# Kernel tuning notes

Measured on AMD Instinct MI355X. Metric: run time of the kernel, lower is better.

Reference implementation:

```python
"""Hybrid decoder trunk: 2 layers of parallel head groups (differential attention | causal multi-scale pooling) + SwiGLU FFN.

Inputs:
  x          (BATCH, SEQ, D_MODEL)            residual-stream input
  norm1_g    (DEPTH, D_MODEL)                 pre-mixer RMSNorm gains
  w_in       (DEPTH, D_MODEL, IN_WIDTH)       single combined input projection [q | k | v | pool]
  lam_qk     (DEPTH, 4, DIFF_HEAD_DIM)        lambda re-parameterisation vectors (q1, k1, q2, k2)
  subln_g    (DEPTH, DIFF_V_DIM)              per-head RMSNorm gain of differential attention
  pool_w     (DEPTH, N_POOL_GROUPS, C, C)     per-group linear map of the pooling mixer
  pool_scale (DEPTH, POOL_WIDTH)              per-channel scale of the pooling mixer
  w_out      (DEPTH, MIX_WIDTH, D_MODEL)      single output projection over concatenated head groups
  norm2_g    (DEPTH, D_MODEL)                 pre-FFN RMSNorm gains
  w_gate, w_up (DEPTH, D_MODEL, D_FF); w_down (DEPTH, D_FF, D_MODEL)  SwiGLU FFN
  final_g    (D_MODEL,)                       final RMSNorm gain
Output: (BATCH, SEQ, D_MODEL)
"""
import math
import jax, jax.numpy as jnp
from jax import lax

D_MODEL = 1024
BATCH = 8
SEQ = 2048
DEPTH = 2

MIX_WIDTH = D_MODEL
ATTN_WIDTH = MIX_WIDTH // 2
POOL_WIDTH = MIX_WIDTH - ATTN_WIDTH
N_DIFF_HEADS = 4
DIFF_HEAD_DIM = ATTN_WIDTH // N_DIFF_HEADS // 2
DIFF_V_DIM = 2 * DIFF_HEAD_DIM
POOL_WINDOWS = (2, 4, 8, 16)
N_POOL_GROUPS = len(POOL_WINDOWS)
POOL_GROUP_DIM = POOL_WIDTH // N_POOL_GROUPS
IN_WIDTH = 3 * ATTN_WIDTH + POOL_WIDTH
FF_MULTIPLE = 256
D_FF = ((8 * D_MODEL + 3 * FF_MULTIPLE - 1) // (3 * FF_MULTIPLE)) * FF_MULTIPLE
Q_BLOCK = 128
NORM_EPS = 1e-5


def rms_norm(x, g):
    xf = x.astype(jnp.float32)
    y = xf * lax.rsqrt(jnp.mean(xf * xf, axis=-1, keepdims=True) + NORM_EPS)
    return (y * g.astype(jnp.float32)).astype(x.dtype)


def lambda_init(layer):
    return 0.8 - 0.6 * math.exp(-0.3 * layer)


def diff_attention(q, k, v, lam):
    """q, k: (B, S, H, 2, d); v: (B, S, H, 2d); lam: scalar f32.
    Causal (softmax(q1 k1^T) - lam * softmax(q2 k2^T)) v, swept over 128-query blocks
    against the causal key prefix. Returns (B, S, H, 2d)."""
    seq = q.shape[1]
    scale = DIFF_HEAD_DIM ** -0.5
    q1 = jnp.transpose(q[:, :, :, 0, :], (0, 2, 1, 3)) * scale
    q2 = jnp.transpose(q[:, :, :, 1, :], (0, 2, 1, 3)) * scale
    k1 = jnp.transpose(k[:, :, :, 0, :], (0, 2, 1, 3))
    k2 = jnp.transpose(k[:, :, :, 1, :], (0, 2, 1, 3))
    vh = jnp.transpose(v, (0, 2, 1, 3)).astype(jnp.float32)
    outs = []
    for blk in range(seq // Q_BLOCK):
        start = blk * Q_BLOCK
        end = start + Q_BLOCK
        mask = jnp.arange(end)[None, :] <= (start + jnp.arange(Q_BLOCK))[:, None]
        s1 = jnp.einsum('bhqd,bhkd->bhqk', q1[:, :, start:end], k1[:, :, :end]).astype(jnp.float32)
        s2 = jnp.einsum('bhqd,bhkd->bhqk', q2[:, :, start:end], k2[:, :, :end]).astype(jnp.float32)
        s1 = jnp.where(mask, s1, -jnp.inf)
        s2 = jnp.where(mask, s2, -jnp.inf)
        attn = jax.nn.softmax(s1, axis=-1) - lam * jax.nn.softmax(s2, axis=-1)
        outs.append(jnp.einsum('bhqk,bhkv->bhqv', attn, vh[:, :, :end]))
    o = jnp.concatenate(outs, axis=2)
    return jnp.transpose(o, (0, 2, 1, 3)).astype(v.dtype)


def causal_multiscale_pool(u, pool_w, pool_scale):
    """u: (B, S, POOL_WIDTH). Group g: trailing mean over POOL_WINDOWS[g] positions
    (cumulative-sum form, count clipped at the sequence start) minus the token,
    then per-group linear map; finally per-channel scale."""
    seq = u.shape[1]
    pos_count = (jnp.arange(seq) + 1)[None, :, None]
    ys = []
    for g, w in enumerate(POOL_WINDOWS):
        ug = u[..., g * POOL_GROUP_DIM:(g + 1) * POOL_GROUP_DIM].astype(jnp.float32)
        cs = jnp.cumsum(ug, axis=1)
        prev = jnp.pad(cs, ((0, 0), (w, 0), (0, 0)))[:, :seq]
        count = jnp.minimum(pos_count, w).astype(jnp.float32)
        resid = (cs - prev) / count - ug
        ys.append(jnp.einsum('bsc,cd->bsd', resid, pool_w[g].astype(jnp.float32)))
    y = jnp.concatenate(ys, axis=-1) * pool_scale.astype(jnp.float32)
    return y.astype(u.dtype)


def setup_inputs(seed: int = 0) -> dict:
    key = jax.random.key(seed)
    ks = jax.random.split(key, 14)
    f32 = jnp.float32
    def nrm(k, shape, fan_in):
        return jax.random.normal(k, shape, f32) * (fan_in ** -0.5)
    def gain(k, shape):
        return 1.0 + 0.02 * jax.random.normal(k, shape, f32)
    return {
        "x": jax.random.normal(ks[0], (BATCH, SEQ, D_MODEL), f32),
        "norm1_g": gain(ks[1], (DEPTH, D_MODEL)),
        "w_in": nrm(ks[2], (DEPTH, D_MODEL, IN_WIDTH), D_MODEL),
        "lam_qk": 0.1 * jax.random.normal(ks[3], (DEPTH, 4, DIFF_HEAD_DIM), f32),
        "subln_g": gain(ks[4], (DEPTH, DIFF_V_DIM)),
        "pool_w": nrm(ks[5], (DEPTH, N_POOL_GROUPS, POOL_GROUP_DIM, POOL_GROUP_DIM), POOL_GROUP_DIM),
        "pool_scale": gain(ks[6], (DEPTH, POOL_WIDTH)),
        "w_out": nrm(ks[7], (DEPTH, MIX_WIDTH, D_MODEL), MIX_WIDTH),
        "norm2_g": gain(ks[8], (DEPTH, D_MODEL)),
        "w_gate": nrm(ks[9], (DEPTH, D_MODEL, D_FF), D_MODEL),
        "w_up": nrm(ks[10], (DEPTH, D_MODEL, D_FF), D_MODEL),
        "w_down": nrm(ks[11], (DEPTH, D_FF, D_MODEL), D_FF),
        "final_g": gain(ks[12], (D_MODEL,)),
    }


def reference(x, norm1_g, w_in, lam_qk, subln_g, pool_w, pool_scale, w_out,
              norm2_g, w_gate, w_up, w_down, final_g):
    bsz, seq, _ = x.shape
    for layer in range(DEPTH):
        lam0 = lambda_init(layer)
        h = rms_norm(x, norm1_g[layer])
        proj = jnp.einsum('bsd,de->bse', h, w_in[layer])
        q = proj[..., :ATTN_WIDTH].reshape(bsz, seq, N_DIFF_HEADS, 2, DIFF_HEAD_DIM)
        k = proj[..., ATTN_WIDTH:2 * ATTN_WIDTH].reshape(bsz, seq, N_DIFF_HEADS, 2, DIFF_HEAD_DIM)
        v = proj[..., 2 * ATTN_WIDTH:3 * ATTN_WIDTH].reshape(bsz, seq, N_DIFF_HEADS, DIFF_V_DIM)
        u = proj[..., 3 * ATTN_WIDTH:]
        lq = lam_qk[layer].astype(jnp.float32)
        lam = (jnp.exp(jnp.sum(lq[0] * lq[1])) - jnp.exp(jnp.sum(lq[2] * lq[3])) + lam0)
        a = diff_attention(q, k, v, lam)
        a = (rms_norm(a, subln_g[layer]) * (1.0 - lam0)).reshape(bsz, seq, ATTN_WIDTH)
        p = causal_multiscale_pool(u, pool_w[layer], pool_scale[layer])
        mixed = jnp.concatenate([a, p], axis=-1)
        x = x + jnp.einsum('bse,ed->bsd', mixed, w_out[layer])
        h2 = rms_norm(x, norm2_g[layer])
        gate = jnp.einsum('bsd,df->bsf', h2, w_gate[layer])
        up = jnp.einsum('bsd,df->bsf', h2, w_up[layer])
        x = x + jnp.einsum('bsf,fd->bsd', jax.nn.silu(gate) * up, w_down[layer])
    return rms_norm(x, final_g)
```

## Files before the change

kernel.hip:

```cpp
#include <hip/hip_runtime.h>
#include <cstdio>
#include <cstdint>
#include <cmath>

constexpr int BATCH = 8, SEQ = 2048, DM = 1024, DEPTH = 2, M = BATCH * SEQ;
constexpr int NH = 4, DV = 128, ATTW = 512, INW = 2048, DFF = 2816, NGU = 2 * DFF;
constexpr float EPS = 1e-5f;
constexpr float C2 = 0.125f * 1.4426950408889634f;
constexpr float LAM0_0 = 0.2f, LAM0_1 = 0.35550906759096926f;
constexpr int NSSQ = 16;

#define MK_ONE_LAUNCH 1
#define MK_NAIVE_MASK 0u
namespace pg8 {
#define PG8_LAS __attribute__((address_space(3)))
typedef unsigned short bf16_t;
typedef short bf16x8 __attribute__((ext_vector_type(8)));
typedef float f32x4 __attribute__((ext_vector_type(4)));
typedef unsigned u32x4 __attribute__((ext_vector_type(4)));
constexpr int BM = 256, BK = 64, HALF = 128, HTB = HALF * BK * 2  , STAGE_BYTES = 8 * HTB, NXCD = 8, WGM = 8;

__host__ __device__ __forceinline__ int lds_byte(int r, int c) { const int st = (r >> 4) * 2 + (c >> 5), rr = r & 15, cc = c & 31, ob = rr * 64 + cc * 2; return st * 1024 + (ob ^ (((ob >> 9) & 1) << 5)); }
__host__ __device__ __forceinline__ void stage_rc(int b, int& R, int& C) { const int st = b / 1024, sb = b % 1024, swz = sb ^ (((sb >> 9) & 1) << 5); R = (st >> 1) * 16 + swz / 64; C = (st & 1) * 32 + (swz % 64) / 2; }
__host__ __device__ __forceinline__ int perm32(int rho) { const int n = rho >> 4, i = rho & 15; return 8 * (i >> 2) + 4 * n + (i & 3); }
// ... 62 lines not shown
        f32x4 gv[2][2];
#pragma unroll
        for (int bj = 0; bj < 2; ++bj)
#pragma unroll
            for (int n = 0; n < 2; ++n) gv[bj][n] = XB ? *(const f32x4*)(gain + col0 + bj * HALF + 4 * n) : (f32x4){0.f, 0.f, 0.f, 0.f};
#pragma unroll
        for (int ai = 0; ai < 2; ++ai)
#pragma unroll
            for (int m = 0; m < 4; ++m) { const int row = row0 + ai * HALF + m * 16; const size_t off = (size_t)row * DM + col0; float ss = 0.f;
#pragma unroll
                for (int bj = 0; bj < 2; ++bj) { f32x4 x0 = *(const f32x4*)(base + off + bj * HALF), x1 = *(const f32x4*)(base + off + bj * HALF + 4);
                    x0 += acc[ai][bj][m][0]; x1 += acc[ai][bj][m][1];
                    *(f32x4*)(out + off + bj * HALF) = x0; *(f32x4*)(out + off + bj * HALF + 4) = x1;
                    ss += ((x0[0] * x0[0] + x0[1] * x0[1]) + (x0[2] * x0[2] + x0[3] * x0[3])) + ((x1[0] * x1[0] + x1[1] * x1[1]) + (x1[2] * x1[2] + x1[3] * x1[3]));
                    if (XB) { const f32x4 y0 = x0 * gv[bj][0], y1 = x1 * gv[bj][1];
                        u32x4 w; w.x = cvt_pk_bf16(y0[0], y0[1]); w.y = cvt_pk_bf16(y0[2], y0[3]); w.z = cvt_pk_bf16(y1[0], y1[1]); w.w = cvt_pk_bf16(y1[2], y1[3]);
                        *(u32x4*)(XB + off + bj * HALF) = w; } }
                ss += __shfl_xor(ss, 16); ss += __shfl_xor(ss, 32);
                if (fq == 0) SSQ[(size_t)row * NSSQ + 4 * u.pn + wc] = ss;
                asm volatile("" ::: "memory"); }
    }
};

template <class Epi, class Sched, bool ALIGN_EPI = false, bool SP2 = false>
__device__ __forceinline__ void gemm_phase(PG8_LAS unsigned char* lds, const Gemm g, const Sched& S, const Epi& E) {
    int tid_o = threadIdx.x; asm volatile("" : "+v"(tid_o));
    const int tid = tid_o, wid = __builtin_amdgcn_readfirstlane(tid >> 6), lane = tid & 63, wr = wid >> 2, wc = wid & 3, fr = lane & 15, fq = lane >> 4;
    const int K = g.K, nt = K / BK;
    unsigned voffA[2], voffB[2];
#pragma unroll
    for (int i = 0; i < 2; ++i) { int R, C; stage_rc(tid * 16 + i * 8192, R, C); const int Rb = Epi::PERM ? ((R & ~31) + perm32(R & 31)) : R;
        voffA[i] = (unsigned)(R * K + C) * 2u; voffB[i] = (unsigned)(Rb * K + C) * 2u; }
    const size_t kstep = (size_t)(BK * 2);
    const size_t hstep = (size_t)HALF * K * 2;
    const size_t tstep = 2 * hstep;
    const unsigned ldsw = (unsigned)wid * 1024u;
    const int aoff = lds_byte(wr * 64 + fr, fq * 8), boff = lds_byte(wc * 32 + fr, fq * 8);
#define PG8_SA(b, h) (((b) * 2 + (h)) * HTB)
#define PG8_SB(b, h) ((4 + (b) * 2 + (h)) * HTB)
#define PG8_STAGE(bufoff, gbase, voff) do { _Pragma("unroll") for (int _i = 0; _i < 2; ++_i) \
        __builtin_amdgcn_global_load_lds((const unsigned*)((const char*)(gbase) + (voff)[_i]), (PG8_LAS unsigned*)(lds + (bufoff) + ldsw + _i * 8192), 16, 0, 0); } while (0)
#define PG8_LDA(dst, b, h) do { _Pragma("unroll") for (int m = 0; m < 4; ++m) _Pragma("unroll") for (int k = 0; k < 2; ++k) dst[m][k] = *(const PG8_LAS bf16x8*)(lds + PG8_SA(b, h) + aoff + m * 2048 + k * 1024); } while (0)
#define PG8_LDB(dst, b, h) do { _Pragma("unroll") for (int n = 0; n < 2; ++n) _Pragma("unroll") for (int k = 0; k < 2; ++k) dst[n][k] = *(const PG8_LAS bf16x8*)(lds + PG8_SB(b, h) + boff + n * 2048 + k * 1024); } while (0)
#define PG8_MMA(ai, bj, At, Bt) do { __builtin_amdgcn_s_setprio(1); _Pragma("unroll") for (int m = 0; m < 4; ++m) _Pragma("unroll") for (int n = 0; n < 2; ++n) _Pragma("unroll") for (int k = 0; k < 2; ++k) \
        acc[ai][bj][m][n] = __builtin_amdgcn_mfma_f32_16x16x32_bf16(Bt[n][k], At[m][k], acc[ai][bj][m][n], 0, 0, 0); __builtin_amdgcn_s_setprio(0); } while (0)
#define PG8_WAIT_V(n) asm volatile("s_waitcnt vmcnt(" #n ")" ::: "memory")
#define PG8_WAIT_L(n) asm volatile("s_waitcnt lgkmcnt(" #n ")" ::: "memory")
#define PG8_BAR __builtin_amdgcn_s_barrier()
#define PG8_SCHED __builtin_amdgcn_sched_barrier(0)
    Unit cur, nxt; int ui = 0;
    if (!S.next(0, cur)) return;
    f32x4 acc[2][2][4][2];
#pragma unroll
    for (int a = 0; a < 2; ++a)
#pragma unroll
        for (int b = 0; b < 2; ++b)
#pragma unroll
            for (int m = 0; m < 4; ++m)
#pragma unroll
                for (int n = 0; n < 2; ++n) acc[a][b][m][n] = (f32x4){0.f, 0.f, 0.f, 0.f};
    bf16x8 At[4][2], B0[2][2], B1[2][2];
    const char* cA = (const char*)g.A + (size_t)cur.pm * tstep; const char* cB = (const char*)g.Bt + (size_t)cur.pn * tstep;
    S.a_ready(cur);
    if constexpr (SP2) {
        PG8_STAGE(PG8_SB(0, 0), cB, voffB); PG8_STAGE(PG8_SB(0, 1), cB + hstep, voffB); PG8_STAGE(PG8_SA(0, 0), cA, voffA); PG8_STAGE(PG8_SA(0, 1), cA + hstep, voffA);
        if (wr == 1) PG8_BAR;
        PG8_WAIT_V(2); PG8_BAR;
        PG8_STAGE(PG8_SB(1, 0), cB + kstep, voffB); PG8_STAGE(PG8_SA(1, 0), cA + kstep, voffA); PG8_STAGE(PG8_SB(1, 1), cB + hstep + kstep, voffB);
        PG8_WAIT_V(6); PG8_BAR;
    } else {
        PG8_STAGE(PG8_SB(0, 0), cB, voffB); PG8_STAGE(PG8_SA(0, 0), cA, voffA); PG8_STAGE(PG8_SB(0, 1), cB + hstep, voffB); PG8_STAGE(PG8_SA(0, 1), cA + hstep, voffA);
        if (wr == 1) PG8_BAR;
        PG8_WAIT_V(4); PG8_BAR;
        PG8_STAGE(PG8_SB(1, 0), cB + kstep, voffB); PG8_STAGE(PG8_SA(1, 0), cA + kstep, voffA); PG8_STAGE(PG8_SB(1, 1), cB + hstep + kstep, voffB);
        PG8_WAIT_V(6); PG8_BAR;
    }
    for (;;) {
        const bool has_next = S.next(ui + 1, nxt);
        const char* nA = has_next ? (const char*)g.A + (size_t)nxt.pm * tstep : cA; const char* nB = has_next ? (const char*)g.Bt + (size_t)nxt.pn * tstep : cB;
        for (int t = 0; t < nt; t += 2) {
            const bool last = (t == nt - 2);
            const char* a1 = cA + (size_t)(t + 1) * kstep;
            const char* a2 = last ? nA : cA + (size_t)(t + 2) * kstep; const char* b2 = last ? nB : cB + (size_t)(t + 2) * kstep;
            const char* a3 = a2 + kstep; const char* b3 = b2 + kstep;
            if (last && has_next) S.a_ready(nxt);
            if constexpr (SP2) {
            PG8_LDB(B0, 0, 0); PG8_LDB(B1, 0, 1); PG8_SCHED; PG8_LDA(At, 0, 0); PG8_STAGE(PG8_SA(1, 1), a1 + hstep, voffA);
            PG8_WAIT_V(8); PG8_WAIT_L(0); PG8_BAR; PG8_MMA(0, 0, At, B0); PG8_MMA(0, 1, At, B1); PG8_BAR; PG8_SCHED;
            PG8_LDA(At, 0, 1); PG8_STAGE(PG8_SB(0, 0), b2, voffB); PG8_STAGE(PG8_SB(0, 1), b2 + hstep, voffB); PG8_STAGE(PG8_SA(0, 0), a2, voffA);
            PG8_WAIT_V(8); PG8_WAIT_L(0); PG8_BAR; PG8_MMA(1, 0, At, B0); PG8_MMA(1, 1, At, B1); PG8_BAR; PG8_SCHED;
            PG8_LDB(B0, 1, 0); PG8_LDB(B1, 1, 1); PG8_SCHED; PG8_LDA(At, 1, 0); PG8_STAGE(PG8_SA(0, 1), a2 + hstep, voffA);
            PG8_WAIT_V(8); PG8_WAIT_L(0); PG8_BAR; PG8_MMA(0, 0, At, B0); PG8_MMA(0, 1, At, B1); PG8_BAR; PG8_SCHED;
            PG8_LDA(At, 1, 1); PG8_STAGE(PG8_SB(1, 0), b3, voffB); PG8_STAGE(PG8_SB(1, 1), b3 + hstep, voffB); PG8_STAGE(PG8_SA(1, 0), a3, voffA);
            PG8_WAIT_V(8); PG8_WAIT_L(0); PG8_BAR; PG8_MMA(1, 0, At, B0); PG8_MMA(1, 1, At, B1); PG8_BAR; PG8_SCHED;
            } else {
            PG8_LDB(B0, 0, 0); PG8_SCHED; PG8_LDA(At, 0, 0); PG8_STAGE(PG8_SA(1, 1), a1 + hstep, voffA);
            PG8_WAIT_L(8); PG8_BAR; PG8_WAIT_L(0); PG8_MMA(0, 0, At, B0); PG8_BAR; PG8_SCHED;
            PG8_LDB(B1, 0, 1); PG8_STAGE(PG8_SB(0, 0), b2, voffB);
            PG8_BAR; PG8_WAIT_L(0); PG8_MMA(0, 1, At, B1); PG8_BAR;
            PG8_LDA(At, 0, 1); PG8_STAGE(PG8_SA(0, 0), a2, voffA);
            PG8_BAR; PG8_WAIT_L(0); PG8_MMA(1, 0, At, B0); PG8_BAR; PG8_SCHED;
            PG8_STAGE(PG8_SB(0, 1), b2 + hstep, voffB);
            PG8_WAIT_V(6); PG8_BAR; PG8_MMA(1, 1, At, B1); PG8_BAR;
            PG8_LDB(B0, 1, 0); PG8_SCHED; PG8_LDA(At, 1, 0); PG8_STAGE(PG8_SA(0, 1), a2 + hstep, voffA);
            PG8_WAIT_L(8); PG8_BAR; PG8_WAIT_L(0); PG8_MMA(0, 0, At, B0); PG8_BAR; PG8_SCHED;
            PG8_LDB(B1, 1, 1); PG8_STAGE(PG8_SB(1, 0), b3, voffB);
            PG8_BAR; PG8_WAIT_L(0); PG8_MMA(0, 1, At, B1); PG8_BAR;
            PG8_LDA(At, 1, 1); PG8_STAGE(PG8_SA(1, 0), a3, voffA);
            PG8_BAR; PG8_WAIT_L(0); PG8_MMA(1, 0, At, B0); PG8_BAR; PG8_SCHED;
            PG8_STAGE(PG8_SB(1, 1), b3 + hstep, voffB);
            PG8_WAIT_V(6); PG8_BAR; PG8_MMA(1, 1, At, B1); PG8_BAR;
            }
        }
        if constexpr (ALIGN_EPI) { if (wr == 0) PG8_BAR; }
        if constexpr (!Epi::AFTER_DRAIN) { E(acc, cur, wr, wc, fr, fq); S.done(cur); }
        if (!has_next) break;
#pragma unroll
        for (int a = 0; a < 2; ++a)
#pragma unroll
            for (int b = 0; b < 2; ++b)
#pragma unroll
                for (int m = 0; m < 4; ++m)
#pragma unroll
                    for (int n = 0; n < 2; ++n) acc[a][b][m][n] = (f32x4){0.f, 0.f, 0.f, 0.f};
        cur = nxt; cA = nA; cB = nB; ++ui;
        if constexpr (ALIGN_EPI) { if (wr == 1) PG8_BAR; }
    }
    PG8_WAIT_V(0);
    if constexpr (!ALIGN_EPI) { if (wr == 0) PG8_BAR; }
    PG8_BAR;
    if constexpr (Epi::AFTER_DRAIN) { E.fused(acc, cur, wr, wc, fr, fq, lds, wid, lane); S.done(cur); }
#undef PG8_SA
#undef PG8_SB
#undef PG8_STAGE
#undef PG8_LDA
#undef PG8_LDB
#undef PG8_MMA
#undef PG8_WAIT_V
#undef PG8_WAIT_L
#undef PG8_BAR
#undef PG8_SCHED
}
}
namespace dattn {
typedef unsigned short bf16_t;
typedef short bf16x8 __attribute__((ext_vector_type(8)));
typedef short s16x4 __attribute__((ext_vector_type(4)));
typedef float f32x16 __attribute__((ext_vector_type(16)));
typedef float f32x4 __attribute__((ext_vector_type(4)));
typedef unsigned u32x4 __attribute__((ext_vector_type(4)));
typedef short v4i16_t __attribute__((ext_vector_type(4)));
#define DA_LAS __attribute__((address_space(3)))
typedef DA_LAS const char* lds_cptr;
constexpr int QB = 128, KVBLK = 64, PITCH = INW, NSLOT = 3, SLOTB = 16384;
constexpr int LDS_K = 0, LDS_V = NSLOT * SLOTB, LDS_WS = 2 * NSLOT * SLOTB, LDS_BYTES = LDS_WS + 8 * 256;
constexpr int LDS_XCH = 0;
constexpr float THR = 6.0f;
__device__ __forceinline__ int crow(int r, int hi) { return (r & 3) + 8 * (r >> 2) + 4 * hi; }
__device__ __forceinline__ void glds16(const void* gsrc, unsigned lds_dst) { unsigned keep;
    asm volatile("s_mov_b32 %0, m0\n\ts_mov_b32 m0, %2\n\ts_nop 0\n\tglobal_load_lds_dwordx4 %1, off\n\ts_mov_b32 m0, %0" : "=&s"(keep) : "v"(gsrc), "s"(lds_dst) : "memory"); }
typedef float f32x2_t __attribute__((ext_vector_type(2))); typedef __bf16 bf16x2_t __attribute__((ext_vector_type(2)));
__device__ __forceinline__ unsigned cvtpk_s(float lo, float hi) { f32x2_t v = {lo, hi}; bf16x2_t b = __builtin_convertvector(v, bf16x2_t); return __builtin_bit_cast(unsigned, b); }
__device__ __forceinline__ s16x4 vtr(lds_cptr p) { return __builtin_bit_cast(s16x4, __builtin_amdgcn_ds_read_tr16_b64_v4i16((DA_LAS v4i16_t*)p)); }
#define DA_WAIT_BAR(N) asm volatile("s_waitcnt vmcnt(" #N ") lgkmcnt(0)\n\ts_barrier" ::: "memory")
#define DA_MFMA(a, b, c) __builtin_amdgcn_mfma_f32_32x32x16_bf16(a, b, c, 0, 0, 0)

__device__ __forceinline__ void attn_unit(int b, int h, int qb, const bf16_t* PROJ, bf16_t* MIX, float lam, const float* sg, float oml0, char* shm) {
    int tid_o = threadIdx.x; asm volatile("" : "+v"(tid_o));
    const int tid = tid_o, lane = tid & 63, r32 = lane & 31, hi = lane >> 5;
    const int wid = __builtin_amdgcn_readfirstlane(tid >> 6), c = wid >> 2, wq = wid & 3;
    const long rowbase = (long)b * SEQ; const int q0 = qb * QB;
    const bf16_t* Qw = PROJ + (rowbase + q0 + wq * 32) * PITCH + h * 128 + c * 64;
    const bf16_t* Kh = PROJ + rowbase * PITCH + ATTW + h * 128;
    const bf16_t* Vh = PROJ + rowbase * PITCH + 2 * ATTW + h * 128;
    const unsigned lds0 = (unsigned)(uintptr_t)shm;
    const lds_cptr shm3 = (lds_cptr)shm;
    DA_LAS float* wsf = (DA_LAS float*)(shm3 + LDS_WS) + wid * 64;
    const bf16_t* ksrc = Kh + (long)lane * PITCH + wid * 8;
    const bf16_t* vsrc = Vh + (long)(16 * (wid & 3) + (lane >> 2)) * PITCH + (wid >> 2) * 32 + (lane & 3) * 8;
    const unsigned kdst = lds0 + LDS_K + wid * 1024, vdst = lds0 + LDS_V + wid * 1024;
#define DA_RFL(x) ((unsigned)__builtin_amdgcn_readfirstlane((int)(x)))
#define DA_DMA_TILE(t, slot) do { const long go_ = (long)(t) * KVBLK * PITCH; const unsigned so_ = (unsigned)(slot); \
        glds16(ksrc + go_, DA_RFL(kdst + so_)); glds16(ksrc + go_ + 64, DA_RFL(kdst + so_ + 8192)); \
        glds16(vsrc + go_, DA_RFL(vdst + so_)); glds16(vsrc + go_ + 64, DA_RFL(vdst + so_ + 8192)); } while (0)
    const int NT = 2 * (qb + 1);
    DA_DMA_TILE(0, 0); DA_DMA_TILE(1, SLOTB);
    bf16x8 qr[4];
#pragma unroll
    for (int d0 = 0; d0 < 4; ++d0) qr[d0] = *(const bf16x8*)(Qw + (long)r32 * PITCH + d0 * 16 + hi * 8);
    float m = -1e30f, l = 0.f;
    f32x16 o[4];
#pragma unroll
    for (int i = 0; i < 4; ++i) o[i] = f32x16{};
    int s_cur = 0, s_nxt = SLOTB, s_free = 2 * SLOTB;
    const lds_cptr kp0 = shm3 + LDS_K + c * 8192 + hi * 1024 + r32 * 16;
    const lds_cptr vp0 = shm3 + LDS_V + ((lane >> 4) & 1) * 32 + (lane & 3) * 8 + (4 * hi + ((lane & 15) >> 2)) * 64;
    const int qrel = wq * 32 + r32;
    for (int t = 0; t < NT; ++t) {
        if (t + 1 < NT) { DA_WAIT_BAR(4); } else { DA_WAIT_BAR(0); }
        if (t + 2 < NT) DA_DMA_TILE(t + 2, s_free);
        f32x16 p0 = f32x16{}, p1 = f32x16{};
        { const lds_cptr kp = kp0 + s_cur;
#pragma unroll
          for (int d0 = 0; d0 < 4; ++d0) { const bf16x8 b0 = *(const DA_LAS bf16x8*)(kp + d0 * 2048), b1 = *(const DA_LAS bf16x8*)(kp + d0 * 2048 + 512);
              p0 = DA_MFMA(b0, qr[d0], p0); p1 = DA_MFMA(b1, qr[d0], p1); } }
        if (t >= NT - 2) { const int kb = 64 * (t - (NT - 2)) + 4 * hi;
#pragma unroll
            for (int r = 0; r < 16; ++r) { const int kv = kb + (r & 3) + 8 * (r >> 2); if (kv > qrel) p0[r] = -INFINITY; if (kv + 32 > qrel) p1[r] = -INFINITY; } }
        float rm = fmaxf(p0[0], p1[0]);
#pragma unroll
        for (int r = 1; r < 16; ++r) rm = fmaxf(rm, fmaxf(p0[r], p1[r]));
        { auto rr = __builtin_amdgcn_permlane32_swap(__float_as_uint(rm), __float_as_uint(rm), false, false); rm = fmaxf(__uint_as_float(rr[0]), __uint_as_float(rr[1])); }
        if (__any(rm > m + THR)) {
            const float mn = fmaxf(m, rm), f = __builtin_amdgcn_exp2f(m - mn); m = mn; l *= f;
            if (hi == 0) wsf[r32] = f;
#pragma unroll
            for (int r = 0; r < 16; ++r) { const float fr_ = wsf[crow(r, hi)];
#pragma unroll
                for (int db = 0; db < 4; ++db) o[db][r] *= fr_; }
        }
        float sacc = 0.f;
#pragma unroll
        for (int r = 0; r < 16; ++r) { p0[r] = __builtin_amdgcn_exp2f(p0[r] - m); p1[r] = __builtin_amdgcn_exp2f(p1[r] - m); sacc += p0[r] + p1[r]; }
        l += sacc;
        u32x4 pw[4];
#pragma unroll
        for (int i = 0; i < 4; ++i) { pw[0][i] = cvtpk_s(p0[2 * i], p0[2 * i + 1]); pw[1][i] = cvtpk_s(p0[8 + 2 * i], p0[9 + 2 * i]); pw[2][i] = cvtpk_s(p1[2 * i], p1[2 * i + 1]); pw[3][i] = cvtpk_s(p1[8 + 2 * i], p1[9 + 2 * i]); }
        { const lds_cptr vp = vp0 + s_cur;
#pragma unroll
          for (int db = 0; db < 4; ++db)
#pragma unroll
              for (int ks = 0; ks < 4; ++ks) { const s16x4 lo = vtr(vp + db * 4096 + ks * 1024), hv = vtr(vp + db * 4096 + ks * 1024 + 512);
                  const bf16x8 vf = (bf16x8){lo[0], lo[1], lo[2], lo[3], hv[0], hv[1], hv[2], hv[3]};
                  o[db] = DA_MFMA(__builtin_bit_cast(bf16x8, pw[ks]), vf, o[db]); } }
        { const int tmp = s_cur; s_cur = s_nxt; s_nxt = s_free; s_free = tmp; }
    }
    { auto rr = __builtin_amdgcn_permlane32_swap(__float_as_uint(l), __float_as_uint(l), false, false); l = __uint_as_float(rr[0]) + __uint_as_float(rr[1]); }
    if (hi == 0) wsf[32 + r32] = (c == 1 ? lam : 1.0f) / l;
    asm volatile("s_waitcnt lgkmcnt(0)\n\ts_barrier" ::: "memory");
    DA_LAS float* xch = (DA_LAS float*)(shm3 + LDS_XCH) + wq * 4096;
    if (c == 1) {
#pragma unroll
        for (int r = 0; r < 16; ++r) { const float rl = wsf[32 + crow(r, hi)];
#pragma unroll
            for (int db = 0; db < 4; ++db) xch[(db * 16 + r) * 64 + lane] = o[db][r] * rl; }
    }
    asm volatile("s_waitcnt lgkmcnt(0)\n\ts_barrier" ::: "memory");
    if (c == 0) {
#pragma unroll
        for (int r = 0; r < 16; ++r) { const float rl = wsf[32 + crow(r, hi)];
#pragma unroll
            for (int db = 0; db < 4; ++db) o[db][r] = o[db][r] * rl - xch[(db * 16 + r) * 64 + lane]; }
        asm volatile("s_waitcnt lgkmcnt(0)" ::: "memory");
#pragma unroll
        for (int r = 0; r < 16; ++r)
#pragma unroll
            for (int db = 0; db < 4; ++db) xch[crow(r, hi) * 128 + db * 32 + r32] = o[db][r];
        asm volatile("s_waitcnt lgkmcnt(0)" ::: "memory");
        const int dcol = 8 * (lane & 15);
        const f32x4 g0 = *(const f32x4*)(sg + dcol), g1 = *(const f32x4*)(sg + dcol + 4);
        bf16_t* Ow = MIX + (rowbase + q0 + wq * 32) * DM + h * 128 + dcol;
#pragma unroll
        for (int i = 0; i < 8; ++i) { const int row = 4 * i + (lane >> 4);
            const f32x4 v0 = *(const DA_LAS f32x4*)(xch + row * 128 + dcol), v1 = *(const DA_LAS f32x4*)(xch + row * 128 + dcol + 4);
            float ss = ((v0[0] * v0[0] + v0[1] * v0[1]) + (v0[2] * v0[2] + v0[3] * v0[3])) + ((v1[0] * v1[0] + v1[1] * v1[1]) + (v1[2] * v1[2] + v1[3] * v1[3]));
            ss += __shfl_xor(ss, 1); ss += __shfl_xor(ss, 2); ss += __shfl_xor(ss, 4); ss += __shfl_xor(ss, 8);
            const float rs = oml0 / sqrtf(ss * (1.0f / DV) + EPS);
            const f32x4 y0 = v0 * g0 * rs, y1 = v1 * g1 * rs;
            u32x4 w; w.x = cvtpk_s(y0[0], y0[1]); w.y = cvtpk_s(y0[2], y0[3]); w.z = cvtpk_s(y1[0], y1[1]); w.w = cvtpk_s(y1[2], y1[3]);
            *(u32x4*)(Ow + (long)row * DM) = w; }
    }
    asm volatile("s_waitcnt lgkmcnt(0)\n\ts_barrier" ::: "memory");
#undef DA_DMA_TILE
#undef DA_RFL
}
template <int W> __device__ __forceinline__ void pool_rows4(const bf16_t* PROJ, bf16_t* MIX, int row0, int g, int lane) {
    const int row = row0 + (lane >> 4), c8 = g * 128 + (lane & 15) * 8, t = row & (SEQ - 1);
    const bf16_t* up = PROJ + (size_t)row * INW + 3 * ATTW + c8;
    u32x4 v[W];
#pragma unroll
    for (int i = 0; i < W; ++i) v[i] = *(const u32x4*)(up - (size_t)(i <= t ? i : t) * INW);
    float s[8];
#pragma unroll
    for (int j = 0; j < 8; ++j) s[j] = 0.f;
#pragma unroll
    for (int i = 0; i < W; ++i) { const float msk = (i <= t) ? 1.0f : 0.0f;
#pragma unroll
        for (int j = 0; j < 4; ++j) { s[2 * j] = fmaf(msk, __uint_as_float(v[i][j] << 16), s[2 * j]); s[2 * j + 1] = fmaf(msk, __uint_as_float(v[i][j] & 0xffff0000u), s[2 * j + 1]); } }
    const float rn = 1.0f / (float)((t + 1 < W) ? (t + 1) : W); u32x4 o;
#pragma unroll
    for (int j = 0; j < 4; ++j) o[j] = cvtpk_s(s[2 * j] * rn - __uint_as_float(v[0][j] << 16), s[2 * j + 1] * rn - __uint_as_float(v[0][j] & 0xffff0000u));
    *(u32x4*)(MIX + (size_t)row * DM + ATTW + c8) = o;
}
__device__ __forceinline__ void attn_pool_phase(char* lds, const bf16_t* PROJ, bf16_t* MIX, const float* lam_qk, float lam0, const float* sg, int vcu, int G) {
    const int lane = threadIdx.x & 63;
    float s1 = lam_qk[lane] * lam_qk[64 + lane], s2 = lam_qk[128 + lane] * lam_qk[192 + lane];
#pragma unroll
    for (int o = 1; o < 64; o <<= 1) { s1 += __shfl_xor(s1, o); s2 += __shfl_xor(s2, o); }
    const float lam = expf(s1) - expf(s2) + lam0;
    for (int v = vcu; v < BATCH * NH * 8; v += G) { const int bh = v >> 3, s = v & 7;
        attn_unit(bh >> 2, bh & 3, s, PROJ, MIX, lam, sg, 1.0f - lam0, lds);
        attn_unit(bh >> 2, bh & 3, 15 - s, PROJ, MIX, lam, sg, 1.0f - lam0, lds); }
    { const int wave = __builtin_amdgcn_readfirstlane((int)threadIdx.x >> 6);
      for (int it = vcu * 8 + wave; it < M; it += G * 8) { const int g = it & 3, row0 = (it >> 2) * 4;
          if (g == 0) pool_rows4<2>(PROJ, MIX, row0, 0, lane); else if (g == 1) pool_rows4<4>(PROJ, MIX, row0, 1, lane);
          else if (g == 2) pool_rows4<8>(PROJ, MIX, row0, 2, lane); else pool_rows4<16>(PROJ, MIX, row0, 3, lane); } }
}
#undef DA_WAIT_BAR
#undef DA_MFMA
}

constexpr int NWAVES = 8;
constexpr int NPHASE = 2 + 5 * DEPTH;
constexpr size_t MiB = 1u << 20;
constexpr size_t WS_CTL = 0, CTL_ZERO_BYTES = 65536;
constexpr size_t WS_W1 = 1 * MiB;
constexpr size_t WS_WO = 9 * MiB;
constexpr size_t WS_WGU = 13 * MiB;
constexpr size_t WS_WD = 35 * MiB;
constexpr size_t WS_SSQ = 46 * MiB;
constexpr size_t WS_XB = 48 * MiB;
constexpr size_t WS_PROJ = 80 * MiB;
constexpr size_t WS_MIX = 144 * MiB;
constexpr size_t WS_H = 80 * MiB;
constexpr size_t WS_END = 176 * MiB;
static_assert(WS_H + (size_t)M * DFF * 2 <= WS_END && WS_MIX + (size_t)M * DM * 2 <= WS_END && WS_SSQ + (size_t)M * NSSQ * 4 <= WS_XB, "ws map");
constexpr int CW_BAR = 1024;
constexpr int RING_OFF = 0, RING_BYTES = 131072;
constexpr int LDSCTL_OFF = RING_BYTES, MISC_OFF = LDSCTL_OFF + 320;
constexpr int LDS_BYTES = 147456;
static_assert(MISC_OFF + 128 <= LDS_BYTES && dattn::LDS_BYTES <= RING_BYTES && pg8::STAGE_BYTES <= RING_BYTES, "LDS map");

#define GAS __attribute__((address_space(1)))
#define LAS __attribute__((address_space(3)))
typedef unsigned short bf16;
typedef unsigned v4u __attribute__((ext_vector_type(4)));
typedef unsigned v2u __attribute__((ext_vector_type(2)));
typedef float f32x4 __attribute__((ext_vector_type(4)));
typedef short bf16x8 __attribute__((ext_vector_type(8)));
typedef GAS unsigned gu32;
#define RLX_AGENT __ATOMIC_RELAXED, __HIP_MEMORY_SCOPE_AGENT
#define LDS_WAIT() asm volatile("s_waitcnt lgkmcnt(0)" ::: "memory")
__device__ __forceinline__ unsigned f2bf(float f) { unsigned u = __builtin_bit_cast(unsigned, f); return (u + 0x7fffu + ((u >> 16) & 1u)) >> 16; }
__device__ __forceinline__ unsigned pk2(float lo, float hi) { return f2bf(lo) | (f2bf(hi) << 16); }
__device__ __forceinline__ float bf2f(bf16 b) { return __builtin_bit_cast(float, (unsigned)b << 16); }

#define XB_TMO      128
#define XB_XCNT(j)  (256  + 64 * (j))
#define XB_XSUB(j)  (1280 + 64 * (j))
#define XB_XGEN(j)  (2304 + 64 * (j))
#define XB_TOP      3328
#define XB_TOPGEN   3392
#define XCD_BAR_WORDS 3456
#define XB_SPIN_CAP (1u << 18)

__device__ __forceinline__ unsigned xb_ld(unsigned* p)              { return __hip_atomic_load(p, __ATOMIC_RELAXED, __HIP_MEMORY_SCOPE_AGENT); }
__device__ __forceinline__ unsigned xb_add(unsigned* p, unsigned v) { return __hip_atomic_fetch_add(p, v, __ATOMIC_RELAXED, __HIP_MEMORY_SCOPE_AGENT); }
__device__ __forceinline__ unsigned xb_xcc_id() { return (unsigned)__builtin_amdgcn_s_getreg((3 << 11) | 20) & 0xFu; }
#define XB_SPIN(cond, bar) do { unsigned _sp = 0; while (cond) { __builtin_amdgcn_s_sleep(1); \
    if ((++_sp & 255u) == 0u) { if (xb_ld(&(bar)[XB_TMO])) break; if (_sp > XB_SPIN_CAP) { atomicAdd(&(bar)[XB_TMO], 1u); break; } } } } while (0)

struct XcdBarrier {
    unsigned* bar; unsigned x;
    volatile LAS unsigned* st;
};

__device__ __forceinline__ XcdBarrier xcd_barrier_post(unsigned* bar, volatile LAS unsigned* st) {
    XcdBarrier b; b.bar = bar; b.x = xb_xcc_id(); b.st = st;
    if (threadIdx.x == 0) (void)xb_add(&bar[XB_XCNT(b.x)], 1u);
    return b;
}
__device__ __forceinline__ void xcd_barrier_complete(unsigned* bar, unsigned x, unsigned& nloc, unsigned& nx) {
    const unsigned G = gridDim.x * gridDim.y * gridDim.z;
    unsigned sum, cnt, mine, sp = 0u;
    for (;;) {
        sum = 0u; cnt = 0u; mine = 0u;
#pragma unroll
        for (unsigned j = 0; j < 16; ++j) { const unsigned c = xb_ld(&bar[XB_XCNT(j)]); sum += c; cnt += (c > 0u) ? 1u : 0u; mine = (j == x) ? c : mine; }
        if (sum == G) break;
        __builtin_amdgcn_s_sleep(1);
        if ((++sp & 255u) == 0u) { if (xb_ld(&bar[XB_TMO])) break; if (sp > XB_SPIN_CAP) { atomicAdd(&bar[XB_TMO], 1u); break; } }
    }
    nloc = mine > 0u ? mine : 1u; nx = cnt > 0u ? cnt : 1u;
}

__device__ __forceinline__ void xcd_barrier(const XcdBarrier& b) {
    asm volatile("s_waitcnt vmcnt(0)" ::: "memory");
    __syncthreads();
    if (threadIdx.x == 0) {
// ... 380 lines not shown
```

Before: 1.138 ms.

## Stagger diff-attention wave groups with lagged PV, buffer-load DMA, and folded max subtraction

```diff
diff --git a/kernel.hip b/kernel.hip
--- a/kernel.hip
+++ b/kernel.hip
@@ -238,18 +238,64 @@
 typedef short v4i16_t __attribute__((ext_vector_type(4)));
 #define DA_LAS __attribute__((address_space(3)))
 typedef DA_LAS const char* lds_cptr;
-constexpr int QB = 128, KVBLK = 64, PITCH = INW, NSLOT = 3, SLOTB = 16384;
-constexpr int LDS_K = 0, LDS_V = NSLOT * SLOTB, LDS_WS = 2 * NSLOT * SLOTB, LDS_BYTES = LDS_WS + 8 * 256;
+constexpr int QB = 128, KVBLK = 64, PITCH = INW, NSLOT_K = 3, NSLOT_V = 4, SLOTB = 16384;
+constexpr int LDS_K = 0, LDS_V = NSLOT_K * SLOTB, LDS_WS = (NSLOT_K + NSLOT_V) * SLOTB, LDS_BYTES = LDS_WS + 8 * 256;
 constexpr int LDS_XCH = 0;
 constexpr float THR = 6.0f;
 __device__ __forceinline__ int crow(int r, int hi) { return (r & 3) + 8 * (r >> 2) + 4 * hi; }
-__device__ __forceinline__ void glds16(const void* gsrc, unsigned lds_dst) { unsigned keep;
-    asm volatile("s_mov_b32 %0, m0\n\ts_mov_b32 m0, %2\n\ts_nop 0\n\tglobal_load_lds_dwordx4 %1, off\n\ts_mov_b32 m0, %0" : "=&s"(keep) : "v"(gsrc), "s"(lds_dst) : "memory"); }
+__device__ __forceinline__ void dma16(unsigned voff, __amdgpu_buffer_rsrc_t srd, unsigned soff, unsigned lds_dst) { unsigned keep;
+    asm volatile("s_mov_b32 %0, m0\n\ts_mov_b32 m0, %4\n\ts_nop 4\n\tbuffer_load_dwordx4 %1, %2, %3 offen lds\n\ts_mov_b32 m0, %0" : "=&s"(keep) : "v"(voff), "s"(srd), "s"(soff), "s"(lds_dst) : "memory"); }
 typedef float f32x2_t __attribute__((ext_vector_type(2))); typedef __bf16 bf16x2_t __attribute__((ext_vector_type(2)));
 __device__ __forceinline__ unsigned cvtpk_s(float lo, float hi) { f32x2_t v = {lo, hi}; bf16x2_t b = __builtin_convertvector(v, bf16x2_t); return __builtin_bit_cast(unsigned, b); }
 __device__ __forceinline__ s16x4 vtr(lds_cptr p) { return __builtin_bit_cast(s16x4, __builtin_amdgcn_ds_read_tr16_b64_v4i16((DA_LAS v4i16_t*)p)); }
+__device__ __forceinline__ float max3f(float a, float b, float c) { float r; asm("v_max3_f32 %0, %1, %2, %3" : "=v"(r) : "v"(a), "v"(b), "v"(c)); return r; }
+__device__ __forceinline__ float max2f(float a, float b) { float r; asm("v_max_f32_e32 %0, %1, %2" : "=v"(r) : "v"(a), "v"(b)); return r; }
 #define DA_WAIT_BAR(N) asm volatile("s_waitcnt vmcnt(" #N ") lgkmcnt(0)\n\ts_barrier" ::: "memory")
 #define DA_MFMA(a, b, c) __builtin_amdgcn_mfma_f32_32x32x16_bf16(a, b, c, 0, 0, 0)
+
+__device__ __forceinline__ void qk_tile(f32x16& p0, f32x16& p1, lds_cptr kp, const bf16x8 (&qr)[4], const f32x16& negm) {
+#pragma unroll
+    for (int d0 = 0; d0 < 4; ++d0) { const bf16x8 b0 = *(const DA_LAS bf16x8*)(kp + d0 * 2048), b1 = *(const DA_LAS bf16x8*)(kp + d0 * 2048 + 512);
+        if (d0 == 0) { p0 = DA_MFMA(b0, qr[0], negm); p1 = DA_MFMA(b1, qr[0], negm); } else { p0 = DA_MFMA(b0, qr[d0], p0); p1 = DA_MFMA(b1, qr[d0], p1); } }
+}
+__device__ __forceinline__ void pv_tile(f32x16 (&o)[4], lds_cptr vp, const u32x4 (&pw)[4]) {
+#pragma unroll
+    for (int db = 0; db < 4; ++db)
+#pragma unroll
+        for (int ks = 0; ks < 4; ++ks) { const s16x4 lo = vtr(vp + db * 4096 + ks * 1024), hv = vtr(vp + db * 4096 + ks * 1024 + 512);
+            const bf16x8 vf = (bf16x8){lo[0], lo[1], lo[2], lo[3], hv[0], hv[1], hv[2], hv[3]};
+            o[db] = DA_MFMA(__builtin_bit_cast(bf16x8, pw[ks]), vf, o[db]);
+            if (ks == 3) __builtin_amdgcn_sched_barrier(0); }
+}
+template <bool MASK> __device__ __forceinline__ void softmax_tile(f32x16& p0, f32x16& p1, u32x4 (&pw)[4], f32x16 (&o)[4], f32x16& negm, float& m, float& l, bool first, int kb, int qrel, int hi, int r32, DA_LAS float* wsf) {
+    if (MASK) {
+#pragma unroll
+        for (int r = 0; r < 16; ++r) { const int kv = kb + (r & 3) + 8 * (r >> 2); if (kv > qrel) p0[r] = -INFINITY; if (kv + 32 > qrel) p1[r] = -INFINITY; } }
+    float a = max3f(p0[0], p0[1], p1[0]), b = max3f(p0[2], p0[3], p1[1]); a = max3f(a, p1[2], p1[3]);
+#pragma unroll
+    for (int r = 4; r < 16; r += 4) { a = max3f(a, p0[r], p0[r + 1]); b = max3f(b, p0[r + 2], p0[r + 3]); a = max3f(a, p1[r], p1[r + 1]); b = max3f(b, p1[r + 2], p1[r + 3]); }
+    float rm = max2f(a, b);
+    { auto rr = __builtin_amdgcn_permlane32_swap(__float_as_uint(rm), __float_as_uint(rm), false, false); rm = max2f(__uint_as_float(rr[0]), __uint_as_float(rr[1])); }
+    if (first || __any(rm > THR)) {
+        const float dl = first ? rm : fmaxf(rm, 0.f); m += dl;
+#pragma unroll
+        for (int r = 0; r < 16; ++r) { p0[r] -= dl; p1[r] -= dl; }
+#pragma unroll
+        for (int r = 0; r < 16; ++r) negm[r] = -m;
+        if (!first) { const float f = __builtin_amdgcn_exp2f(-dl); l *= f;
+            if (hi == 0) wsf[r32] = f;
+#pragma unroll
+            for (int r = 0; r < 16; ++r) { const float fr_ = wsf[crow(r, hi)];
+#pragma unroll
+                for (int db = 0; db < 4; ++db) o[db][r] *= fr_; } }
+    }
+    float sacc = 0.f;
+#pragma unroll
+    for (int r = 0; r < 16; ++r) { p0[r] = __builtin_amdgcn_exp2f(p0[r]); p1[r] = __builtin_amdgcn_exp2f(p1[r]); sacc += p0[r] + p1[r]; }
+    l += sacc;
+#pragma unroll
+    for (int i = 0; i < 4; ++i) { pw[0][i] = cvtpk_s(p0[2 * i], p0[2 * i + 1]); pw[1][i] = cvtpk_s(p0[8 + 2 * i], p0[9 + 2 * i]); pw[2][i] = cvtpk_s(p1[2 * i], p1[2 * i + 1]); pw[3][i] = cvtpk_s(p1[8 + 2 * i], p1[9 + 2 * i]); }
+}
 
 __device__ __forceinline__ void attn_unit(int b, int h, int qb, const bf16_t* PROJ, bf16_t* MIX, float lam, const float* sg, float oml0, char* shm) {
     int tid_o = threadIdx.x; asm volatile("" : "+v"(tid_o));
@@ -257,70 +303,60 @@
     const int wid = __builtin_amdgcn_readfirstlane(tid >> 6), c = wid >> 2, wq = wid & 3;
     const long rowbase = (long)b * SEQ; const int q0 = qb * QB;
     const bf16_t* Qw = PROJ + (rowbase + q0 + wq * 32) * PITCH + h * 128 + c * 64;
-    const bf16_t* Kh = PROJ + rowbase * PITCH + ATTW + h * 128;
-    const bf16_t* Vh = PROJ + rowbase * PITCH + 2 * ATTW + h * 128;
     const unsigned lds0 = (unsigned)(uintptr_t)shm;
     const lds_cptr shm3 = (lds_cptr)shm;
     DA_LAS float* wsf = (DA_LAS float*)(shm3 + LDS_WS) + wid * 64;
-    const bf16_t* ksrc = Kh + (long)lane * PITCH + wid * 8;
-    const bf16_t* vsrc = Vh + (long)(16 * (wid & 3) + (lane >> 2)) * PITCH + (wid >> 2) * 32 + (lane & 3) * 8;
+    const __amdgpu_buffer_rsrc_t srd = __builtin_amdgcn_make_buffer_rsrc((void*)(PROJ + rowbase * PITCH), (short)0, SEQ * PITCH * 2, 0x00020000);
+    const unsigned kvoff = (unsigned)(lane * PITCH + ATTW + h * 128 + wid * 8) * 2u;
+    const unsigned vvoff = (unsigned)((16 * (wid & 3) + (lane >> 2)) * PITCH + 2 * ATTW + h * 128 + (wid >> 2) * 32 + (lane & 3) * 8) * 2u;
     const unsigned kdst = lds0 + LDS_K + wid * 1024, vdst = lds0 + LDS_V + wid * 1024;
 #define DA_RFL(x) ((unsigned)__builtin_amdgcn_readfirstlane((int)(x)))
-#define DA_DMA_TILE(t, slot) do { const long go_ = (long)(t) * KVBLK * PITCH; const unsigned so_ = (unsigned)(slot); \
-        glds16(ksrc + go_, DA_RFL(kdst + so_)); glds16(ksrc + go_ + 64, DA_RFL(kdst + so_ + 8192)); \
-        glds16(vsrc + go_, DA_RFL(vdst + so_)); glds16(vsrc + go_ + 64, DA_RFL(vdst + so_ + 8192)); } while (0)
+#define DA_DMA_TILE(t, kslot, vslot) do { const unsigned so_ = DA_RFL((unsigned)(t) * (unsigned)(KVBLK * PITCH * 2)); \
+        dma16(kvoff, srd, so_, DA_RFL(kdst + (kslot))); dma16(kvoff, srd, so_ + 128u, DA_RFL(kdst + (kslot) + 8192)); \
+        dma16(vvoff, srd, so_, DA_RFL(vdst + (vslot))); dma16(vvoff, srd, so_ + 128u, DA_RFL(vdst + (vslot) + 8192)); } while (0)
     const int NT = 2 * (qb + 1);
-    DA_DMA_TILE(0, 0); DA_DMA_TILE(1, SLOTB);
+    DA_DMA_TILE(0, 0, 0); DA_DMA_TILE(1, SLOTB, SLOTB);
     bf16x8 qr[4];
 #pragma unroll
     for (int d0 = 0; d0 < 4; ++d0) qr[d0] = *(const bf16x8*)(Qw + (long)r32 * PITCH + d0 * 16 + hi * 8);
-    float m = -1e30f, l = 0.f;
-    f32x16 o[4];
+    float m = 0.f, l = 0.f;
+    f32x16 o[4], negm = f32x16{};
 #pragma unroll
     for (int i = 0; i < 4; ++i) o[i] = f32x16{};
-    int s_cur = 0, s_nxt = SLOTB, s_free = 2 * SLOTB;
+    int ks_cur = 0, ks_nxt = SLOTB, ks_free = 2 * SLOTB;
+    int vs_prev = 3 * SLOTB, vs_cur = 0, vs_nxt = SLOTB, vs_free = 2 * SLOTB;
     const lds_cptr kp0 = shm3 + LDS_K + c * 8192 + hi * 1024 + r32 * 16;
     const lds_cptr vp0 = shm3 + LDS_V + ((lane >> 4) & 1) * 32 + (lane & 3) * 8 + (4 * hi + ((lane & 15) >> 2)) * 64;
     const int qrel = wq * 32 + r32;
-    for (int t = 0; t < NT; ++t) {
-        if (t + 1 < NT) { DA_WAIT_BAR(4); } else { DA_WAIT_BAR(0); }
-        if (t + 2 < NT) DA_DMA_TILE(t + 2, s_free);
-        f32x16 p0 = f32x16{}, p1 = f32x16{};
-        { const lds_cptr kp = kp0 + s_cur;
-#pragma unroll
-          for (int d0 = 0; d0 < 4; ++d0) { const bf16x8 b0 = *(const DA_LAS bf16x8*)(kp + d0 * 2048), b1 = *(const DA_LAS bf16x8*)(kp + d0 * 2048 + 512);
-              p0 = DA_MFMA(b0, qr[d0], p0); p1 = DA_MFMA(b1, qr[d0], p1); } }
-        if (t >= NT - 2) { const int kb = 64 * (t - (NT - 2)) + 4 * hi;
-#pragma unroll
-            for (int r = 0; r < 16; ++r) { const int kv = kb + (r & 3) + 8 * (r >> 2); if (kv > qrel) p0[r] = -INFINITY; if (kv + 32 > qrel) p1[r] = -INFINITY; } }
-        float rm = fmaxf(p0[0], p1[0]);
-#pragma unroll
-        for (int r = 1; r < 16; ++r) rm = fmaxf(rm, fmaxf(p0[r], p1[r]));
-        { auto rr = __builtin_amdgcn_permlane32_swap(__float_as_uint(rm), __float_as_uint(rm), false, false); rm = fmaxf(__uint_as_float(rr[0]), __uint_as_float(rr[1])); }
-        if (__any(rm > m + THR)) {
-            const float mn = fmaxf(m, rm), f = __builtin_amdgcn_exp2f(m - mn); m = mn; l *= f;
-            if (hi == 0) wsf[r32] = f;
-#pragma unroll
-            for (int r = 0; r < 16; ++r) { const float fr_ = wsf[crow(r, hi)];
-#pragma unroll
-                for (int db = 0; db < 4; ++db) o[db][r] *= fr_; }
-        }
-        float sacc = 0.f;
-#pragma unroll
-        for (int r = 0; r < 16; ++r) { p0[r] = __builtin_amdgcn_exp2f(p0[r] - m); p1[r] = __builtin_amdgcn_exp2f(p1[r] - m); sacc += p0[r] + p1[r]; }
-        l += sacc;
-        u32x4 pw[4];
-#pragma unroll
-        for (int i = 0; i < 4; ++i) { pw[0][i] = cvtpk_s(p0[2 * i], p0[2 * i + 1]); pw[1][i] = cvtpk_s(p0[8 + 2 * i], p0[9 + 2 * i]); pw[2][i] = cvtpk_s(p1[2 * i], p1[2 * i + 1]); pw[3][i] = cvtpk_s(p1[8 + 2 * i], p1[9 + 2 * i]); }
-        { const lds_cptr vp = vp0 + s_cur;
-#pragma unroll
-          for (int db = 0; db < 4; ++db)
-#pragma unroll
-              for (int ks = 0; ks < 4; ++ks) { const s16x4 lo = vtr(vp + db * 4096 + ks * 1024), hv = vtr(vp + db * 4096 + ks * 1024 + 512);
-                  const bf16x8 vf = (bf16x8){lo[0], lo[1], lo[2], lo[3], hv[0], hv[1], hv[2], hv[3]};
-                  o[db] = DA_MFMA(__builtin_bit_cast(bf16x8, pw[ks]), vf, o[db]); } }
-        { const int tmp = s_cur; s_cur = s_nxt; s_nxt = s_free; s_free = tmp; }
-    }
+    u32x4 pw[4];
+#define DA_STEP(ROLE, MASKED, t) do { \
+        if ((t) + 1 < NT) { DA_WAIT_BAR(4); } else { DA_WAIT_BAR(0); }     \
+        if ((t) + 2 < NT) DA_DMA_TILE((t) + 2, ks_free, vs_free); \
+        f32x16 p0, p1; \
+        if (ROLE == 0) { \
+            qk_tile(p0, p1, kp0 + ks_cur, qr, negm); \
+            softmax_tile<MASKED>(p0, p1, pw, o, negm, m, l, (t) == 0, 64 * ((t) - (NT - 2)) + 4 * hi, qrel, hi, r32, wsf); \
+            pv_tile(o, vp0 + vs_cur, pw); \
+        } else { \
+            if ((t) > 0) pv_tile(o, vp0 + vs_prev, pw); \
+            qk_tile(p0, p1, kp0 + ks_cur, qr, negm); \
+            softmax_tile<MASKED>(p0, p1, pw, o, negm, m, l, (t) == 0, 64 * ((t) - (NT - 2)) + 4 * hi, qrel, hi, r32, wsf); \
+        } \
+        { const int tk = ks_cur; ks_cur = ks_nxt; ks_nxt = ks_free; ks_free = tk; const int tv = vs_prev; vs_prev = vs_cur; vs_cur = vs_nxt; vs_nxt = vs_free; vs_free = tv; } \
+    } while (0)
+    if (c == 0) {
+        int t = 0;
+        for (; t < NT - 2; ++t) DA_STEP(0, false, t);
+        DA_STEP(0, true, t); ++t;
+        DA_STEP(0, true, t);
+    } else {
+        int t = 0;
+        for (; t < NT - 2; ++t) DA_STEP(1, false, t);
+        DA_STEP(1, true, t); ++t;
+        DA_STEP(1, true, t);
+        pv_tile(o, vp0 + vs_prev, pw);
+    }
+#undef DA_STEP
     { auto rr = __builtin_amdgcn_permlane32_swap(__float_as_uint(l), __float_as_uint(l), false, false); l = __uint_as_float(rr[0]) + __uint_as_float(rr[1]); }
     if (hi == 0) wsf[32 + r32] = (c == 1 ? lam : 1.0f) / l;
     asm volatile("s_waitcnt lgkmcnt(0)\n\ts_barrier" ::: "memory");
```

Result: faster. 1.099 ms (-3.4%).
